# Performance work log

Measured on AMD Instinct MI355X. Metric: run time of the kernel, lower is better.

Reference implementation:

```python
"""Hybrid bidirectional encoder trunk: DEPTH interleaved pre-RMSNorm residual layers.
Layer i uses token mixer (i mod 3) alone:
  A = dense bidirectional grouped-query attention with per-head RMS-normalised q/k and
      2-D axial rotary positions (row = t // GRID_W, column = t % GRID_W), swept in 128-query blocks;
  B = LongNet-style mixture of centred dilated sliding windows (head groups with (window, dilation)
      = (128,1), (512,4), (2048,16)), keys gathered by stride, ALiBi distance penalty, group outputs
      weighted by their softmax denominators;
  C = +-128 windowed grouped-query attention with ALiBi and a learned per-head sink logit, banded blocks.
Every layer is followed by a squared-ReLU MLP (hidden 4*D_MODEL). One final RMSNorm.
Input x: (BATCH, SEQ, D_MODEL) float32. Output: (BATCH, SEQ, D_MODEL).
"""
import jax
import jax.numpy as jnp
from jax import lax

D_MODEL = 1024
BATCH = 8
SEQ = 4096
DEPTH = 4

N_MIXERS = 3
HEAD_DIM = 64
BLOCK_Q = 128
GRID_W = 64
RMS_EPS = 1e-6
D_FF = 4 * D_MODEL
A_HEADS = D_MODEL // HEAD_DIM
A_KV_HEADS = A_HEADS // 4
ROPE_THETA = 10000.0
B_GROUPS = ((128, 1), (512, 4), (2048, 16))
B_HEADS_PER_GROUP = 6
B_KV_PER_GROUP = 2
C_HEADS = D_MODEL // HEAD_DIM
C_KV_HEADS = C_HEADS // 4
C_WINDOW = 128


def rmsnorm(x, gain):
    xf = x.astype(jnp.float32)
    y = xf * lax.rsqrt(jnp.mean(xf * xf, axis=-1, keepdims=True) + RMS_EPS)
    return (y * gain.astype(jnp.float32)).astype(x.dtype)


def alibi_slopes(n_heads):
    return 2.0 ** (-8.0 * jnp.arange(1, n_heads + 1, dtype=jnp.float32) / n_heads)


def stack_blocks(y, batch, seq):
    y = jnp.moveaxis(y, 0, 1)
    return y.reshape((batch, seq) + y.shape[3:])


def axial_rope_angles(seq):
    rows = seq // GRID_W
    row = jnp.repeat(jnp.arange(rows, dtype=jnp.float32), GRID_W)
    col = jnp.tile(jnp.arange(GRID_W, dtype=jnp.float32), rows)
    axis_dim = HEAD_DIM // 2
    inv_freq = ROPE_THETA ** (-jnp.arange(0, axis_dim, 2, dtype=jnp.float32) / axis_dim)
    return row[:, None] * inv_freq, col[:, None] * inv_freq


def rotate(x, ang):
    shape = (ang.shape[0],) + (1,) * (x.ndim - 3) + (ang.shape[1],)
    cos = jnp.cos(ang).reshape(shape).astype(x.dtype)
    sin = jnp.sin(ang).reshape(shape).astype(x.dtype)
    x1, x2 = jnp.split(x, 2, axis=-1)
    return jnp.concatenate([x1 * cos - x2 * sin, x2 * cos + x1 * sin], axis=-1)


def axial_rope(x, ang_row, ang_col):
    half = HEAD_DIM // 2
    return jnp.concatenate([rotate(x[..., :half], ang_row), rotate(x[..., half:], ang_col)], axis=-1)


def mixer_a(h, w_qkv, q_gain, k_gain, w_o):
    b, s, _ = h.shape
    rep = A_HEADS // A_KV_HEADS
    qkv = h @ w_qkv
    q, k, v = jnp.split(qkv, [A_HEADS * HEAD_DIM, (A_HEADS + A_KV_HEADS) * HEAD_DIM], axis=-1)
    q = rmsnorm(q.reshape(b, s, A_KV_HEADS, rep, HEAD_DIM), q_gain)
    k = rmsnorm(k.reshape(b, s, A_KV_HEADS, HEAD_DIM), k_gain)
    v = v.reshape(b, s, A_KV_HEADS, HEAD_DIM)
    ang_row, ang_col = axial_rope_angles(s)
    q = axial_rope(q, ang_row, ang_col) * (HEAD_DIM ** -0.5)
    k = axial_rope(k, ang_row, ang_col)

    def block(i):
        qb = lax.dynamic_slice_in_dim(q, i * BLOCK_Q, BLOCK_Q, axis=1)
        sc = jnp.einsum('bqhgd,bkhd->bhgqk', qb, k).astype(jnp.float32)
        p = jax.nn.softmax(sc, axis=-1).astype(v.dtype)
        o = jnp.einsum('bhgqk,bkhd->bqhgd', p, v)
        return o.reshape(b, BLOCK_Q, A_HEADS * HEAD_DIM)

    o = stack_blocks(lax.map(block, jnp.arange(s // BLOCK_Q)), b, s)
    return o @ w_o


def mixer_b(h, w_qkv, w_o):
    b, s, _ = h.shape
    n_g = len(B_GROUPS)
    rep = B_HEADS_PER_GROUP // B_KV_PER_GROUP
    nq = n_g * B_HEADS_PER_GROUP * HEAD_DIM
    nk = n_g * B_KV_PER_GROUP * HEAD_DIM
    qkv = h @ w_qkv
    q, k, v = jnp.split(qkv, [nq, nq + nk], axis=-1)
    q = q.reshape(b, s, n_g, B_KV_PER_GROUP, rep, HEAD_DIM) * (HEAD_DIM ** -0.5)
    k = k.reshape(b, s, n_g, B_KV_PER_GROUP, HEAD_DIM)
    v = v.reshape(b, s, n_g, B_KV_PER_GROUP, HEAD_DIM)
    slopes = alibi_slopes(n_g * B_HEADS_PER_GROUP).reshape(n_g, B_KV_PER_GROUP, rep)
    outs, lses = [], []
    for g, (window, dil) in enumerate(B_GROUPS):
        n_side = (window // 2) // dil
        offs = jnp.arange(-n_side, n_side + 1) * dil
        bias = -slopes[g][:, :, None, None] * jnp.abs(offs).astype(jnp.float32)
        qg, kg, vg = q[:, :, g], k[:, :, g], v[:, :, g]

        def block(i, qg=qg, kg=kg, vg=vg, offs=offs, bias=bias):
            start = i * BLOCK_Q
            idx = start + jnp.arange(BLOCK_Q)[:, None] + offs[None, :]
            valid = (idx >= 0) & (idx < s)
            idx = jnp.clip(idx, 0, s - 1)
            kb = jnp.take(kg, idx, axis=1)
            vb = jnp.take(vg, idx, axis=1)
            qb = lax.dynamic_slice_in_dim(qg, start, BLOCK_Q, axis=1)
            sc = jnp.einsum('bqhgd,bqnhd->bhgqn', qb, kb).astype(jnp.float32) + bias
            sc = jnp.where(valid, sc, -jnp.inf)
            m = jnp.max(sc, axis=-1, keepdims=True)
            p = jnp.exp(sc - m)
            den = jnp.sum(p, axis=-1, keepdims=True)
            o = jnp.einsum('bhgqn,bqnhd->bqhgd', (p / den).astype(vb.dtype), vb)
            lse = (m + jnp.log(den))[..., 0].transpose(0, 3, 1, 2)
            return o, lse

        o_g, lse_g = lax.map(block, jnp.arange(s // BLOCK_Q))
        outs.append(stack_blocks(o_g, b, s))
        lses.append(stack_blocks(lse_g, b, s))
    alpha = jax.nn.softmax(jnp.stack(lses, axis=2), axis=2)
    o = jnp.stack(outs, axis=2) * alpha[..., None].astype(h.dtype)
    return o.reshape(b, s, nq) @ w_o


def mixer_c(h, w_qkv, sinks, w_o):
    b, s, _ = h.shape
    rep = C_HEADS // C_KV_HEADS
    span = BLOCK_Q + 2 * C_WINDOW
    qkv = h @ w_qkv
    q, k, v = jnp.split(qkv, [C_HEADS * HEAD_DIM, (C_HEADS + C_KV_HEADS) * HEAD_DIM], axis=-1)
    q = q.reshape(b, s, C_KV_HEADS, rep, HEAD_DIM) * (HEAD_DIM ** -0.5)
    pad = ((0, 0), (C_WINDOW, C_WINDOW), (0, 0), (0, 0))
    kp = jnp.pad(k.reshape(b, s, C_KV_HEADS, HEAD_DIM), pad)
    vp = jnp.pad(v.reshape(b, s, C_KV_HEADS, HEAD_DIM), pad)
    slopes = alibi_slopes(C_HEADS).reshape(C_KV_HEADS, rep)[:, :, None, None]
    sink = sinks.astype(jnp.float32).reshape(1, C_KV_HEADS, rep, 1, 1)

    def block(i):
        start = i * BLOCK_Q
        qb = lax.dynamic_slice_in_dim(q, start, BLOCK_Q, axis=1)
        kb = lax.dynamic_slice_in_dim(kp, start, span, axis=1)
        vb = lax.dynamic_slice_in_dim(vp, start, span, axis=1)
        tq = start + jnp.arange(BLOCK_Q)
        tk = start - C_WINDOW + jnp.arange(span)
        dist = jnp.abs(tk[None, :] - tq[:, None])
        valid = (dist <= C_WINDOW) & (tk[None, :] >= 0) & (tk[None, :] < s)
        sc = jnp.einsum('bqhgd,bkhd->bhgqk', qb, kb).astype(jnp.float32)
        sc = jnp.where(valid, sc - slopes * dist.astype(jnp.float32), -jnp.inf)
        logits = jnp.concatenate([sc, jnp.broadcast_to(sink, sc.shape[:-1] + (1,))], axis=-1)
        p = jax.nn.softmax(logits, axis=-1)[..., :-1].astype(vb.dtype)
        o = jnp.einsum('bhgqk,bkhd->bqhgd', p, vb)
        return o.reshape(b, BLOCK_Q, C_HEADS * HEAD_DIM)

    o = stack_blocks(lax.map(block, jnp.arange(s // BLOCK_Q)), b, s)
    return o @ w_o


def squared_relu_mlp(h, w1, w2):
    u = jax.nn.relu(h @ w1)
    return (u * u) @ w2


def setup_inputs(seed: int = 0) -> dict:
    key = jax.random.key(seed)
    ks = iter(jax.random.split(key, 32))
    kinds = [i % N_MIXERS for i in range(DEPTH)]
    n_a, n_b, n_c = kinds.count(0), kinds.count(1), kinds.count(2)

    def dense(k, shape):
        return jax.random.normal(k, shape, jnp.float32) * (shape[-2] ** -0.5)

    def gain(k, shape):
        return 1.0 + 0.05 * jax.random.normal(k, shape, jnp.float32)

    a_cols = (A_HEADS + 2 * A_KV_HEADS) * HEAD_DIM
    b_q = len(B_GROUPS) * B_HEADS_PER_GROUP * HEAD_DIM
    b_cols = b_q + 2 * len(B_GROUPS) * B_KV_PER_GROUP * HEAD_DIM
    c_cols = (C_HEADS + 2 * C_KV_HEADS) * HEAD_DIM
    return {
        "x": jax.random.normal(next(ks), (BATCH, SEQ, D_MODEL), jnp.float32),
        "attn_norm": gain(next(ks), (DEPTH, D_MODEL)),
        "mlp_norm": gain(next(ks), (DEPTH, D_MODEL)),
        "a_w_qkv": dense(next(ks), (n_a, D_MODEL, a_cols)),
        "a_q_gain": gain(next(ks), (n_a, HEAD_DIM)),
        "a_k_gain": gain(next(ks), (n_a, HEAD_DIM)),
        "a_w_o": dense(next(ks), (n_a, A_HEADS * HEAD_DIM, D_MODEL)),
        "b_w_qkv": dense(next(ks), (n_b, D_MODEL, b_cols)),
        "b_w_o": dense(next(ks), (n_b, b_q, D_MODEL)),
        "c_w_qkv": dense(next(ks), (n_c, D_MODEL, c_cols)),
        "c_sinks": 0.5 * jax.random.normal(next(ks), (n_c, C_HEADS), jnp.float32),
        "c_w_o": dense(next(ks), (n_c, C_HEADS * HEAD_DIM, D_MODEL)),
        "mlp_w1": dense(next(ks), (DEPTH, D_MODEL, D_FF)),
        "mlp_w2": dense(next(ks), (DEPTH, D_FF, D_MODEL)),
        "final_norm": gain(next(ks), (D_MODEL,)),
    }


def reference(x, attn_norm, mlp_norm, a_w_qkv, a_q_gain, a_k_gain, a_w_o, b_w_qkv, b_w_o,
              c_w_qkv, c_sinks, c_w_o, mlp_w1, mlp_w2, final_norm):
    h = x
    used = [0, 0, 0]
    for layer in range(DEPTH):
        kind = layer % N_MIXERS
        j = used[kind]
        used[kind] += 1
        hn = rmsnorm(h, attn_norm[layer])
        if kind == 0:
            mix = mixer_a(hn, a_w_qkv[j], a_q_gain[j], a_k_gain[j], a_w_o[j])
        elif kind == 1:
            mix = mixer_b(hn, b_w_qkv[j], b_w_o[j])
        else:
            mix = mixer_c(hn, c_w_qkv[j], c_sinks[j], c_w_o[j])
        h = h + mix
        h = h + squared_relu_mlp(rmsnorm(h, mlp_norm[layer]), mlp_w1[layer], mlp_w2[layer])
    return rmsnorm(h, final_norm)
```

## Files before the change

### kernel.hip

```cpp
#include <hip/hip_runtime.h>
#include <hip/hip_cooperative_groups.h>
#include <cstdio>
#include <cstdint>
namespace cg = cooperative_groups;

namespace pg8 {
#define PG8_LAS __attribute__((address_space(3)))
typedef unsigned short bf16_t;
typedef short bf16x8 __attribute__((ext_vector_type(8)));
typedef float f32x4 __attribute__((ext_vector_type(4)));
typedef unsigned u32x4 __attribute__((ext_vector_type(4)));
constexpr int BM = 256, BK = 64, HALF = 128, HTB = HALF * BK * 2  , STAGE_BYTES = 8 * HTB, NXCD = 8, WGM = 8;

__host__ __device__ __forceinline__ int lds_byte(int r, int c) { const int st = (r >> 4) * 2 + (c >> 5), rr = r & 15, cc = c & 31, ob = rr * 64 + cc * 2; return st * 1024 + (ob ^ (((ob >> 9) & 1) << 5)); }
__host__ __device__ __forceinline__ void stage_rc(int b, int& R, int& C) { const int st = b / 1024, sb = b % 1024, swz = sb ^ (((sb >> 9) & 1) << 5); R = (st >> 1) * 16 + swz / 64; C = (st & 1) * 32 + (swz % 64) / 2; }
__host__ __device__ __forceinline__ int perm32(int rho) { const int n = rho >> 4, i = rho & 15; return 8 * (i >> 2) + 4 * n + (i & 3); }

struct Unit { int pm, pn; };
struct Gemm { const bf16_t* A; const bf16_t* Bt; int M, N, K; };

struct StaticOrder {
    int nM, nN, nwg, G, c;
    __host__ __device__ void init(int M, int N, int G_, int c_) { nM = M / BM; nN = N / BM; nwg = nM * nN; G = G_; c = c_; }
    __host__ __device__ bool next(int i, Unit& u) const {
// ... 258 lines not shown
        PG8_WAIT_V(6); PG8_BAR;
    }
    for (;;) {
        const bool has_next = S.next(ui + 1, nxt);
        const char* nA = has_next ? (const char*)g.A + (size_t)nxt.pm * tstep : cA; const char* nB = has_next ? (const char*)g.Bt + (size_t)nxt.pn * tstep : cB;
        for (int t = 0; t < nt; t += 2) {
            const bool last = (t == nt - 2);
            const char* a1 = cA + (size_t)(t + 1) * kstep;
            const char* a2 = last ? nA : cA + (size_t)(t + 2) * kstep; const char* b2 = last ? nB : cB + (size_t)(t + 2) * kstep;
            const char* a3 = a2 + kstep; const char* b3 = b2 + kstep;
            if (last && has_next) S.a_ready(nxt);
            if constexpr (SP2) {
            PG8_LDB(B0, 0, 0); PG8_LDB(B1, 0, 1); PG8_SCHED; PG8_LDA(At, 0, 0); PG8_STAGE(PG8_SA(1, 1), a1 + hstep, voffA);
            PG8_WAIT_V(8); PG8_WAIT_L(0); PG8_BAR; PG8_MMA(0, 0, At, B0); PG8_MMA(0, 1, At, B1); PG8_BAR; PG8_SCHED;
            PG8_LDA(At, 0, 1); PG8_STAGE(PG8_SB(0, 0), b2, voffB); PG8_STAGE(PG8_SB(0, 1), b2 + hstep, voffB); PG8_STAGE(PG8_SA(0, 0), a2, voffA);
            PG8_WAIT_V(8); PG8_WAIT_L(0); PG8_BAR; PG8_MMA(1, 0, At, B0); PG8_MMA(1, 1, At, B1); PG8_BAR; PG8_SCHED;
            PG8_LDB(B0, 1, 0); PG8_LDB(B1, 1, 1); PG8_SCHED; PG8_LDA(At, 1, 0); PG8_STAGE(PG8_SA(0, 1), a2 + hstep, voffA);
            PG8_WAIT_V(8); PG8_WAIT_L(0); PG8_BAR; PG8_MMA(0, 0, At, B0); PG8_MMA(0, 1, At, B1); PG8_BAR; PG8_SCHED;
            PG8_LDA(At, 1, 1); PG8_STAGE(PG8_SB(1, 0), b3, voffB); PG8_STAGE(PG8_SB(1, 1), b3 + hstep, voffB); PG8_STAGE(PG8_SA(1, 0), a3, voffA);
            PG8_WAIT_V(8); PG8_WAIT_L(0); PG8_BAR; PG8_MMA(1, 0, At, B0); PG8_MMA(1, 1, At, B1); PG8_BAR; PG8_SCHED;
            } else {
            PG8_LDB(B0, 0, 0); PG8_SCHED; PG8_LDA(At, 0, 0); PG8_STAGE(PG8_SA(1, 1), a1 + hstep, voffA);
            PG8_WAIT_L(8); PG8_BAR; PG8_WAIT_L(0); PG8_MMA(0, 0, At, B0); PG8_BAR; PG8_SCHED;
            PG8_LDB(B1, 0, 1); PG8_STAGE(PG8_SB(0, 0), b2, voffB);
            PG8_BAR; PG8_WAIT_L(0); PG8_MMA(0, 1, At, B1); PG8_BAR;
            PG8_LDA(At, 0, 1); PG8_STAGE(PG8_SA(0, 0), a2, voffA);
            PG8_BAR; PG8_WAIT_L(0); PG8_MMA(1, 0, At, B0); PG8_BAR; PG8_SCHED;
            PG8_STAGE(PG8_SB(0, 1), b2 + hstep, voffB);
            PG8_WAIT_V(6); PG8_BAR; PG8_MMA(1, 1, At, B1); PG8_BAR;
            PG8_LDB(B0, 1, 0); PG8_SCHED; PG8_LDA(At, 1, 0); PG8_STAGE(PG8_SA(0, 1), a2 + hstep, voffA);
            PG8_WAIT_L(8); PG8_BAR; PG8_WAIT_L(0); PG8_MMA(0, 0, At, B0); PG8_BAR; PG8_SCHED;
            PG8_LDB(B1, 1, 1); PG8_STAGE(PG8_SB(1, 0), b3, voffB);
            PG8_BAR; PG8_WAIT_L(0); PG8_MMA(0, 1, At, B1); PG8_BAR;
            PG8_LDA(At, 1, 1); PG8_STAGE(PG8_SA(1, 0), a3, voffA);
            PG8_BAR; PG8_WAIT_L(0); PG8_MMA(1, 0, At, B0); PG8_BAR; PG8_SCHED;
            PG8_STAGE(PG8_SB(1, 1), b3 + hstep, voffB);
            PG8_WAIT_V(6); PG8_BAR; PG8_MMA(1, 1, At, B1); PG8_BAR;
            }
        }
        if constexpr (ALIGN_EPI) { if (wr == 0) PG8_BAR; }
        if constexpr (!Epi::AFTER_DRAIN) { E(acc, cur, wr, wc, fr, fq); S.done(cur); }
        if (!has_next) break;
#pragma unroll
        for (int a = 0; a < 2; ++a)
#pragma unroll
            for (int b = 0; b < 2; ++b)
#pragma unroll
                for (int m = 0; m < 4; ++m)
#pragma unroll
                    for (int n = 0; n < 2; ++n) acc[a][b][m][n] = (f32x4){0.f, 0.f, 0.f, 0.f};
        cur = nxt; cA = nA; cB = nB; ++ui;
        if constexpr (ALIGN_EPI) { if (wr == 1) PG8_BAR; }
    }
    PG8_WAIT_V(0);
    if constexpr (!ALIGN_EPI) { if (wr == 0) PG8_BAR; }
    PG8_BAR;
    if constexpr (Epi::AFTER_DRAIN) { E.fused(acc, cur, wr, wc, fr, fq, lds, wid, lane); S.done(cur); }
#undef PG8_SA
#undef PG8_SB
#undef PG8_STAGE
#undef PG8_LDA
#undef PG8_LDB
#undef PG8_MMA
#undef PG8_WAIT_V
#undef PG8_WAIT_L
#undef PG8_BAR
#undef PG8_SCHED
}
}
using namespace pg8;
using pg8::bf16_t; using pg8::bf16x8; using pg8::f32x4; using pg8::u32x4; using pg8::cvt_pk_bf16;
#define LAS __attribute__((address_space(3)))
typedef float f32x16 __attribute__((ext_vector_type(16)));
typedef unsigned u32x2 __attribute__((ext_vector_type(2)));
#define LDS_WAIT() asm volatile("s_waitcnt lgkmcnt(0)" ::: "memory")
typedef float f32x2_t __attribute__((ext_vector_type(2)));
typedef __bf16 bf16x2_t __attribute__((ext_vector_type(2)));
__device__ __forceinline__ unsigned cvtpk_s(float lo, float hi) { f32x2_t v = {lo, hi}; bf16x2_t b = __builtin_convertvector(v, bf16x2_t); return __builtin_bit_cast(unsigned, b); }

constexpr size_t WE_QKV0 = 0, WE_QKV1 = WE_QKV0 + 1536 * 1024, WE_QKV2 = WE_QKV1 + 2048 * 1024, WE_QKV3 = WE_QKV2 + 1536 * 1024;
constexpr size_t WE_WO0 = WE_QKV3 + 1536 * 1024, WE_WO1 = WE_WO0 + 1024 * 1024, WE_WO2 = WE_WO1 + 1024 * 1152, WE_WO3 = WE_WO2 + 1024 * 1024;
constexpr size_t WE_W1 = WE_WO3 + 1024 * 1024, WE_W2 = WE_W1 + 4 * (size_t)4096 * 1024, WE_END = WE_W2 + 4 * (size_t)4096 * 1024;
static_assert(WS_W + WE_END * 2 <= WS_HB, "weights fit");

struct Params { const float* in[15]; float* out; unsigned char* ws; };

__device__ __forceinline__ float wave_sum(float v) {
#pragma unroll
    for (int o = 1; o < 64; o <<= 1) v += __shfl_xor(v, o);
    return v;
}

__device__ __forceinline__ void tr_item(const float* __restrict__ W, int K, int N, int Npad, bf16_t* WT, const float* __restrict__ gain, int mode, int nheads, int nperm, LAS float* scr, int item, int lane) {
    const int nblk = Npad >> 5, kb = item / nblk, nb = item - kb * nblk, k0 = 64 * kb, R0 = 32 * nb;
    int src0 = R0; bool valid = true, perm = false;
    if (mode == 1) { const int pn = R0 >> 8, c = R0 & 255, bj = c >> 7, wc = (c >> 5) & 3, hcol = 4 * pn + wc; valid = hcol < nheads; perm = hcol < nperm; src0 = hcol * 64 + 32 * bj; }
#pragma unroll 8
    for (int i = 0; i < 32; ++i) {
        const int kk = 2 * i + (lane >> 5);
        float w = 0.f;
        if (valid) { w = W[(size_t)(k0 + kk) * N + src0 + (lane & 31)]; if (gain) w *= gain[k0 + kk]; }
        scr[kk * 33 + (lane & 31)] = w;
    }
    LDS_WAIT();
    const int c8 = lane & 7;
#pragma unroll
    for (int jj = 0; jj < 4; ++jj) {
        const int e = (lane >> 3) + 8 * jj;
        const int se = perm ? (16 * ((e >> 2) & 1) + 4 * (e >> 3) + (e & 3)) : e;
        const LAS float* s = scr + (8 * c8) * 33 + se;
        u32x4 o; o.x = cvt_pk_bf16(s[0 * 33], s[1 * 33]); o.y = cvt_pk_bf16(s[2 * 33], s[3 * 33]); o.z = cvt_pk_bf16(s[4 * 33], s[5 * 33]); o.w = cvt_pk_bf16(s[6 * 33], s[7 * 33]);
        *(u32x4*)(WT + (size_t)(R0 + e) * K + k0 + 8 * c8) = o;
    }
    LDS_WAIT();
}

__device__ __forceinline__ void prologue(const Params& p, LAS unsigned char* lds, int gw, int NGW, int wave, int lane) {
    float* ss = (float*)(p.ws + WS_SSP);
    bf16_t* WB = (bf16_t*)(p.ws + WS_W);
    LAS float* scr = (LAS float*)(lds + wave * 16384);
    const float* attn_norm = p.in[1]; const float* mlp_norm = p.in[2];
    constexpr int I_QA = 16 * (1536 / 32), I_QB = 16 * (2048 / 32), I_WO = 16 * 32, I_WOB = 18 * 32, I_W1 = 16 * 128, I_W2 = 64 * 32;
    constexpr int NITEMS = 3 * I_QA + I_QB + 3 * I_WO + I_WOB + 4 * I_W1 + 4 * I_W2;
    for (int it = gw; it < NITEMS; it += NGW) {
        int r = it;
        if (r < I_QA) { tr_item(p.in[3], 1024, 1536, 1536, WB + WE_QKV0, attn_norm + 0 * DM, 1, 24, 20, scr, r, lane); continue; } r -= I_QA;
        if (r < I_QB) { tr_item(p.in[7], 1024, 1920, 2048, WB + WE_QKV1, attn_norm + 1 * DM, 1, 30, 0, scr, r, lane); continue; } r -= I_QB;
        if (r < I_QA) { tr_item(p.in[9], 1024, 1536, 1536, WB + WE_QKV2, attn_norm + 2 * DM, 1, 24, 0, scr, r, lane); continue; } r -= I_QA;
        if (r < I_QA) { tr_item(p.in[3] + (size_t)1024 * 1536, 1024, 1536, 1536, WB + WE_QKV3, attn_norm + 3 * DM, 1, 24, 20, scr, r, lane); continue; } r -= I_QA;
        if (r < I_WO) { tr_item(p.in[6], 1024, 1024, 1024, WB + WE_WO0, nullptr, 0, 0, 0, scr, r, lane); continue; } r -= I_WO;
        if (r < I_WOB) { tr_item(p.in[8], 1152, 1024, 1024, WB + WE_WO1, nullptr, 0, 0, 0, scr, r, lane); continue; } r -= I_WOB;
        if (r < I_WO) { tr_item(p.in[11], 1024, 1024, 1024, WB + WE_WO2, nullptr, 0, 0, 0, scr, r, lane); continue; } r -= I_WO;
        if (r < I_WO) { tr_item(p.in[6] + (size_t)1024 * 1024, 1024, 1024, 1024, WB + WE_WO3, nullptr, 0, 0, 0, scr, r, lane); continue; } r -= I_WO;
        if (r < 4 * I_W1) { const int l = r / I_W1; tr_item(p.in[12] + (size_t)l * 1024 * 4096, 1024, 4096, 4096, WB + WE_W1 + (size_t)l * 4096 * 1024, mlp_norm + l * DM, 0, 0, 0, scr, r - l * I_W1, lane); continue; } r -= 4 * I_W1;
        { const int l = r / I_W2; tr_item(p.in[13] + (size_t)l * 4096 * 1024, 4096, 1024, 1024, WB + WE_W2 + (size_t)l * 4096 * 1024, nullptr, 0, 0, 0, scr, r - l * I_W2, lane); }
    }
    const float* x = p.in[0]; bf16_t* hb = (bf16_t*)(p.ws + WS_HB);
    for (int m = gw; m < MTOK; m += NGW) {
        const f32x4* xr = (const f32x4*)(x + (size_t)m * DM) + lane;
        f32x4 v[4]; float s = 0.f;
#pragma unroll
        for (int j = 0; j < 4; ++j) { v[j] = xr[64 * j]; s += (v[j].x * v[j].x + v[j].y * v[j].y) + (v[j].z * v[j].z + v[j].w * v[j].w); }
        s = wave_sum(s);
        u32x2* o8 = (u32x2*)(hb + (size_t)m * DM) + lane;
#pragma unroll
        for (int j = 0; j < 4; ++j) { u32x2 w; w.x = cvt_pk_bf16(v[j].x, v[j].y); w.y = cvt_pk_bf16(v[j].z, v[j].w); o8[64 * j] = w; }
        if (lane < 16) ss[(size_t)m * 16 + lane] = (lane == 0) ? s : 0.f;
    }
}

constexpr int AT_ROWB = 144, AT_TILEB = 64 * AT_ROWB, AT_BUFB = 2 * AT_TILEB;
template <int MODE> __device__ __forceinline__ void attn_phase(LAS unsigned char* lds, const bf16_t* __restrict__ Qg, const bf16_t* __restrict__ Kg, const bf16_t* __restrict__ Vg, bf16_t* Og, float* LSE, const float* __restrict__ sinks) {
    int tid_ = threadIdx.x; asm volatile("" : "+v"(tid_));
    const int tid = tid_, lane = tid & 63, wave = __builtin_amdgcn_readfirstlane(tid >> 6), r32 = lane & 31, hi = lane >> 5;
    constexpr int NQ = (MODE == 0) ? 2 : 1;
    constexpr int QU = 256 * NQ;
    constexpr int NUNITS = (MODE == 1) ? 3 * 768 : 2048 / NQ;
    constexpr int HQ = (MODE == 1) ? 6 : 16, HKV = (MODE == 1) ? 2 : 4, WIN = (MODE == 1) ? 64 : 128, OPITCH = (MODE == 1) ? 1152 : 1024;
    const int srow = tid >> 3, schunk = tid & 7;
    const unsigned sdst = (unsigned)(srow * AT_ROWB + schunk * 16);
    for (int un = blockIdx.x; un < NUNITS; un += gridDim.x) {
        int g = 0, vb, hq, qb;
        if (MODE == 1) { g = un / 768; const int r = un - g * 768; const int nqbs = 4 - 2 * g;   qb = r & ((1 << nqbs) - 1); const int r2 = r >> nqbs; hq = r2 % 6; vb = r2 / 6; }
        else if (MODE == 0) { qb = un & 7; hq = (un >> 3) & 15; vb = un >> 7; }
        else { qb = un & 15; hq = (un >> 4) & 15; vb = un >> 8; }
        const int gsh = 2 * g, lsh = 12 - gsh, L = 1 << lsh;
        const int kvh = (MODE == 1) ? hq / 3 : hq >> 2;
        const int q0 = qb * QU, qw = q0 + 32 * NQ * wave;
        const size_t gq = (MODE == 1) ? (size_t)g * ((size_t)NBATCH * 6 * SEQ * 64) : 0, gk = (MODE == 1) ? (size_t)g * ((size_t)NBATCH * 2 * SEQ * 64) : 0;
        bf16x8 qf[NQ][4];
#pragma unroll
        for (int j = 0; j < NQ; ++j) {
            const bf16_t* qp = Qg + gq + ((((size_t)(vb * HQ + hq)) << lsh) + qw + 32 * j + r32) * 64 + 8 * hi;
#pragma unroll
            for (int s = 0; s < 4; ++s) qf[j][s] = *(const bf16x8*)(qp + 16 * s);
        }
        const bf16_t* kbase = Kg + gk + (((size_t)(vb * HKV + kvh)) << lsh) * 64;
        const bf16_t* vbase = Vg + gk + ((((size_t)(vb * HKV + kvh)) * 64) << lsh);
        int lo = 0, hiT = L >> 6;
        if (MODE != 0) { lo = (q0 - WIN) >> 6; if (lo < 0) lo = 0; int h2 = ((q0 + 255 + WIN) >> 6) + 1; if (h2 < hiT) hiT = h2; }
        float slope2 = 0.f;
        if (MODE == 1) slope2 = exp2f(-8.0f * (float)(g * 6 + hq + 1) / 18.0f) * (float)(1 << gsh) * LOG2E;
        if (MODE == 2) slope2 = exp2f(-8.0f * (float)(hq + 1) / 16.0f) * LOG2E;
        float mrun[NQ], lrun[NQ];
        f32x16 oacc[NQ][2];
#pragma unroll
        for (int j = 0; j < NQ; ++j) {
            mrun[j] = NEG_BIG; lrun[j] = 0.f;
            if (MODE == 2) { mrun[j] = sinks[hq] * LOG2E; lrun[j] = (hi == 0) ? 1.f : 0.f; }
#pragma unroll
            for (int i = 0; i < 16; ++i) { oacc[j][0][i] = 0.f; oacc[j][1][i] = 0.f; }
        }
        u32x4 kreg, vreg;
        kreg = *(const u32x4*)(kbase + (size_t)lo * 4096 + tid * 8);
        vreg = *(const u32x4*)(vbase + ((size_t)srow << lsh) + lo * 64 + schunk * 8);
        *(LAS u32x4*)(lds + sdst) = kreg; *(LAS u32x4*)(lds + AT_TILEB + sdst) = vreg;
        __syncthreads();
        for (int kt = lo; kt < hiT; ++kt) {
            const int buf = (kt - lo) & 1;
            const bool more = (kt + 1 < hiT);
            if (more) {
                kreg = *(const u32x4*)(kbase + (size_t)(kt + 1) * 4096 + tid * 8);
                vreg = *(const u32x4*)(vbase + ((size_t)srow << lsh) + (kt + 1) * 64 + schunk * 8);
            }
            bool active = true;
            if (MODE != 0) active = !((64 * kt + 63 < qw - WIN) || (64 * kt > qw + 31 + WIN));
            if (active) {
                const LAS unsigned char* kl = lds + buf * AT_BUFB;
                const LAS unsigned char* vl = kl + AT_TILEB;
                f32x16 sacc[NQ][2];
#pragma unroll
                for (int kb = 0; kb < 2; ++kb) {
#pragma unroll
                    for (int j = 0; j < NQ; ++j)
#pragma unroll
                        for (int i = 0; i < 16; ++i) sacc[j][kb][i] = 0.f;
#pragma unroll
                    for (int s = 0; s < 4; ++s) {
                        const bf16x8 kf = *(const LAS bf16x8*)(kl + (32 * kb + r32) * AT_ROWB + (2 * s + hi) * 16);
#pragma unroll
                        for (int j = 0; j < NQ; ++j) sacc[j][kb] = __builtin_amdgcn_mfma_f32_32x32x16_bf16(kf, qf[j][s], sacc[j][kb], 0, 0, 0);
                    }
                }
                bf16x8 pf[NQ][2][2];
#pragma unroll
                for (int j = 0; j < NQ; ++j) {
                    if (MODE != 0) {
                        const float fd0 = (float)(64 * kt + 4 * hi - (qw + r32));
#pragma unroll
                        for (int kb = 0; kb < 2; ++kb)
#pragma unroll
                            for (int i = 0; i < 16; ++i) {
                                const float dist = fabsf(fd0 + (float)(32 * kb + 8 * (i >> 2) + (i & 3)));
                                sacc[j][kb][i] = (dist <= (float)WIN) ? (sacc[j][kb][i] - slope2 * dist) : NEG_BIG;
                            }
                    }
                    float mx = sacc[j][0][0];
#pragma unroll
                    for (int i = 1; i < 16; ++i) mx = fmaxf(mx, sacc[j][0][i]);
#pragma unroll
                    for (int i = 0; i < 16; ++i) mx = fmaxf(mx, sacc[j][1][i]);
                    mx = fmaxf(mx, __shfl_xor(mx, 32));
                    if (__builtin_amdgcn_ballot_w64(mx > mrun[j]) != 0ull) {
                        const float mnew = fmaxf(mrun[j], mx);
                        const float alpha = __builtin_amdgcn_exp2f(mrun[j] - mnew);
                        mrun[j] = mnew;
                        lrun[j] *= alpha;
#pragma unroll
                        for (int i = 0; i < 16; ++i) { oacc[j][0][i] *= alpha; oacc[j][1][i] *= alpha; }
                    }
                    const float mcur = mrun[j];
                    float ps = 0.f;
#pragma unroll
                    for (int kb = 0; kb < 2; ++kb)
#pragma unroll
                        for (int i = 0; i < 16; ++i) { const float pv = __builtin_amdgcn_exp2f(sacc[j][kb][i] - mcur); sacc[j][kb][i] = pv; ps += pv; }
                    lrun[j] += ps;
#pragma unroll
                    for (int kb = 0; kb < 2; ++kb)
#pragma unroll
                        for (int hh = 0; hh < 2; ++hh) {
                            u32x4 w; w.x = cvtpk_s(sacc[j][kb][8 * hh + 0], sacc[j][kb][8 * hh + 1]); w.y = cvtpk_s(sacc[j][kb][8 * hh + 2], sacc[j][kb][8 * hh + 3]);
                            w.z = cvtpk_s(sacc[j][kb][8 * hh + 4], sacc[j][kb][8 * hh + 5]); w.w = cvtpk_s(sacc[j][kb][8 * hh + 6], sacc[j][kb][8 * hh + 7]);
                            pf[j][kb][hh] = __builtin_bit_cast(bf16x8, w);
                        }
                }
#pragma unroll
                for (int db = 0; db < 2; ++db)
#pragma unroll
                    for (int kb = 0; kb < 2; ++kb)
#pragma unroll
                        for (int hh = 0; hh < 2; ++hh) {
                            const bf16x8 vf = *(const LAS bf16x8*)(vl + (32 * db + r32) * AT_ROWB + (2 * (2 * kb + hh) + hi) * 16);
#pragma unroll
                            for (int j = 0; j < NQ; ++j) oacc[j][db] = __builtin_amdgcn_mfma_f32_32x32x16_bf16(vf, pf[j][kb][hh], oacc[j][db], 0, 0, 0);
                        }
            }
            if (more) {
                LAS unsigned char* nb = lds + (buf ^ 1) * AT_BUFB;
                *(LAS u32x4*)(nb + sdst) = kreg; *(LAS u32x4*)(nb + AT_TILEB + sdst) = vreg;
            }
            __syncthreads();
        }
#pragma unroll
        for (int j = 0; j < NQ; ++j) {
            const float ltot = lrun[j] + __shfl_xor(lrun[j], 32);
            const float inv = 1.0f / ltot;
            int row, hglob;
            if (MODE == 1) { const int dmask = (1 << gsh) - 1; const int b = vb >> gsh, rr = vb & dmask; row = b * SEQ + rr + ((qw + r32) << gsh); hglob = g * 6 + hq; }
            else { row = vb * SEQ + qw + 32 * j + r32; hglob = hq; }
            bf16_t* op = Og + (size_t)row * OPITCH + hglob * 64 + 4 * hi;
#pragma unroll
            for (int db = 0; db < 2; ++db)
#pragma unroll
                for (int q4 = 0; q4 < 4; ++q4) {
                    u32x2 w; w.x = cvtpk_s(oacc[j][db][4 * q4 + 0] * inv, oacc[j][db][4 * q4 + 1] * inv); w.y = cvtpk_s(oacc[j][db][4 * q4 + 2] * inv, oacc[j][db][4 * q4 + 3] * inv);
                    *(u32x2*)(op + 32 * db + 8 * q4) = w;
                }
            if (MODE == 1) { if (hi == 0) LSE[(size_t)row * 18 + hglob] = mrun[j] + __builtin_amdgcn_logf(ltot); }
        }
    }
}

__device__ __forceinline__ void mixb_fix(bf16_t* Og, const float* LSE, int gw, int NGW, int lane) {
    asm volatile("" : "+v"(lane));
    for (int m = gw; m < MTOK; m += NGW) {
        const float* ls = LSE + (size_t)m * 18;
#pragma unroll
        for (int c3 = 0; c3 < 3; ++c3) {
            const int c = lane + 64 * c3;
            if (c < 144) {
                const int head = c >> 3, g = head / 6, kr = head - 6 * g;
                const float l0 = ls[kr], l1 = ls[6 + kr], l2 = ls[12 + kr];
                const float mx = fmaxf(l0, fmaxf(l1, l2));
                const float e0 = exp2f(l0 - mx), e1 = exp2f(l1 - mx), e2 = exp2f(l2 - mx);
                const float a = ((g == 0) ? e0 : (g == 1) ? e1 : e2) / (e0 + e1 + e2);
                u32x4* pp = (u32x4*)(Og + (size_t)m * 1152) + c;
                u32x4 w = *pp;
                unsigned ww[4] = {w.x, w.y, w.z, w.w};
#pragma unroll
                for (int k = 0; k < 4; ++k) { const float f0 = __builtin_bit_cast(float, ww[k] << 16) * a, f1 = __builtin_bit_cast(float, ww[k] & 0xffff0000u) * a; ww[k] = cvt_pk_bf16(f0, f1); }
                w.x = ww[0]; w.y = ww[1]; w.z = ww[2]; w.w = ww[3];
                *pp = w;
            }
        }
    }
}

#define XB_TMO      128
#define XB_XCNT(j)  (256  + 64 * (j))
#define XB_XSUB(j)  (1280 + 64 * (j))
#define XB_XGEN(j)  (2304 + 64 * (j))
#define XB_TOP      3328
#define XB_TOPGEN   3392
#define XCD_BAR_WORDS 3456
#define XB_SPIN_CAP (1u << 18)

__device__ __forceinline__ unsigned xb_ld(unsigned* p)              { return __hip_atomic_load(p, __ATOMIC_RELAXED, __HIP_MEMORY_SCOPE_AGENT); }
__device__ __forceinline__ unsigned xb_add(unsigned* p, unsigned v) { return __hip_atomic_fetch_add(p, v, __ATOMIC_RELAXED, __HIP_MEMORY_SCOPE_AGENT); }
__device__ __forceinline__ unsigned xb_xcc_id() { return (unsigned)__builtin_amdgcn_s_getreg((3 << 11) | 20) & 0xFu; }
#define XB_SPIN(cond, bar) do { unsigned _sp = 0; while (cond) { __builtin_amdgcn_s_sleep(1); \
    if ((++_sp & 255u) == 0u) { if (xb_ld(&(bar)[XB_TMO])) break; if (_sp > XB_SPIN_CAP) { atomicAdd(&(bar)[XB_TMO], 1u); break; } } } } while (0)

struct XcdBarrier {
    unsigned* bar; unsigned x;
    volatile LAS unsigned* st;
};

__device__ __forceinline__ XcdBarrier xcd_barrier_post(unsigned* bar, volatile LAS unsigned* st) {
    XcdBarrier b; b.bar = bar; b.x = xb_xcc_id(); b.st = st;
    if (threadIdx.x == 0) (void)xb_add(&bar[XB_XCNT(b.x)], 1u);
    return b;
}
__device__ __forceinline__ void xcd_barrier_complete(unsigned* bar, unsigned x, unsigned& nloc, unsigned& nx) {
    const unsigned G = gridDim.x * gridDim.y * gridDim.z;
    unsigned sum, cnt, mine, sp = 0u;
    for (;;) {
        sum = 0u; cnt = 0u; mine = 0u;
#pragma unroll
        for (unsigned j = 0; j < 16; ++j) { const unsigned c = xb_ld(&bar[XB_XCNT(j)]); sum += c; cnt += (c > 0u) ? 1u : 0u; mine = (j == x) ? c : mine; }
        if (sum == G) break;
        __builtin_amdgcn_s_sleep(1);
        if ((++sp & 255u) == 0u) { if (xb_ld(&bar[XB_TMO])) break; if (sp > XB_SPIN_CAP) { atomicAdd(&bar[XB_TMO], 1u); break; } }
    }
    nloc = mine > 0u ? mine : 1u; nx = cnt > 0u ? cnt : 1u;
}

__device__ __forceinline__ void xcd_barrier(const XcdBarrier& b) {
    asm volatile("s_waitcnt vmcnt(0)" ::: "memory");
    __syncthreads();
    if (threadIdx.x == 0) {
        unsigned* bar = b.bar;
        __builtin_amdgcn_s_waitcnt(0);
        unsigned nloc = b.st[0], nx = b.st[1];
        if (nloc == 0u) { xcd_barrier_complete(bar, b.x, nloc, nx); b.st[0] = nloc; b.st[1] = nx; }
        const unsigned old = xb_add(&bar[XB_XSUB(b.x)], 1u);
        const unsigned gen = old / nloc;
        if (old + 1u == (gen + 1u) * nloc) {
            __builtin_amdgcn_fence(__ATOMIC_RELEASE, "agent");
            asm volatile("s_waitcnt vmcnt(0)" ::: "memory");
            const unsigned og = xb_add(&bar[XB_TOP], 1u);
            const unsigned tg = og / nx;
            if (og + 1u == (tg + 1u) * nx) xb_add(&bar[XB_TOPGEN], 1u);
            else XB_SPIN(xb_ld(&bar[XB_TOPGEN]) == tg, bar);
            __builtin_amdgcn_fence(__ATOMIC_ACQUIRE, "agent");
            xb_add(&bar[XB_XGEN(b.x)], 1u);
            asm volatile("s_waitcnt vmcnt(0)" ::: "memory");
        } else {
            XB_SPIN(xb_ld(&bar[XB_XGEN(b.x)]) == gen, bar);
            __builtin_amdgcn_fence(__ATOMIC_ACQUIRE, "agent");
            asm volatile("s_waitcnt vmcnt(0)" ::: "memory");
        }
    }
    __syncthreads();
}

__device__ __forceinline__ void fill_rstd(LAS unsigned char* lds, const pg8::StaticOrder& S, const float* ssp) {
    LAS float* rs = (LAS float*)(lds + LDS_RSTD);
    int tid = threadIdx.x; asm volatile("" : "+v"(tid));
    for (int i0 = 0; i0 < 8; i0 += 2) {
        pg8::Unit u; const int i = i0 + (tid >> 8);
        if (S.next(i, u)) rs[i * 256 + (tid & 255)] = __builtin_amdgcn_rsqf(row_ss(ssp, u.pm * 256 + (tid & 255)) * (1.0f / DM) + RMS_EPS);
    }
    __syncthreads();
}

__global__ void __launch_bounds__(512, 2) fwd_kernel(Params p) {
    extern __shared__ __attribute__((aligned(16))) unsigned char lds_raw[];
    LAS unsigned char* lds = (LAS unsigned char*)lds_raw;
    cg::grid_group grid = cg::this_grid();
    volatile LAS unsigned* xst = (volatile LAS unsigned*)(lds + LDS_BYTES - 64);
    if (threadIdx.x < 2) xst[threadIdx.x] = 0u;
    __syncthreads();
    XcdBarrier xbar = xcd_barrier_post((unsigned*)(p.ws + WS_BAR), xst);
    {
        LAS float* rope = (LAS float*)(lds + LDS_ROPE); LAS float* gl = (LAS float*)(lds + LDS_GAIN);
        for (int i = threadIdx.x; i < 1024; i += 512) { const int pos = i >> 4, f = i & 15; const float ang = (float)pos * exp2f(-(float)f * 0.83048202372184059f); rope[2 * i] = cosf(ang); rope[2 * i + 1] = sinf(ang); }
        if (threadIdx.x < 256) { const int i = threadIdx.x, ja = i >> 7, qk = (i >> 6) & 1, d = i & 63; gl[i] = (qk == 0 ? p.in[4] : p.in[5])[ja * 64 + d]; }
    }
#define GRID_SYNC() do { asm volatile("s_waitcnt vmcnt(0) lgkmcnt(0)" ::: "memory"); grid.sync(); asm volatile("buffer_inv sc1\n\ts_waitcnt vmcnt(0)" ::: "memory"); GRID_SYNC2(); } while (0)
#define XBAR_SYNC() do { xcd_barrier(xbar); asm volatile("buffer_inv sc1\n\ts_waitcnt vmcnt(0)" ::: "memory"); } while (0)
#ifdef PROBE_DUP_SYNC
#define GRID_SYNC2() do { grid.sync(); asm volatile("buffer_inv sc1\n\ts_waitcnt vmcnt(0)" ::: "memory"); } while (0)
#else
#define GRID_SYNC2() do { } while (0)
#endif
    const int tid = threadIdx.x, lane = tid & 63, wave = __builtin_amdgcn_readfirstlane(tid >> 6);
    const int G = gridDim.x, gw = blockIdx.x * 8 + wave, NGW = G * 8;
    unsigned char* ws = p.ws;
#define WSP() ({ unsigned char* q_ = ws; asm volatile("" : "+s"(q_)); q_; })
#define SSP(i) ((float*)(WSP() + WS_SSP) + (size_t)(i) * MTOK * 16)
#define LSE_ ((float*)(WSP() + WS_LSE))
#define WB_ ((bf16_t*)(WSP() + WS_W))
#define HB_ ((bf16_t*)(WSP() + WS_HB))
#define U_ ((bf16_t*)(WSP() + WS_U))
#define Qb_ ((bf16_t*)(WSP() + WS_Q))
#define Kb_ ((bf16_t*)(WSP() + WS_K))
#define Vb_ ((bf16_t*)(WSP() + WS_VT))
#define Ob_ ((bf16_t*)(WSP() + WS_O))
    float* h = p.out;

#ifndef PHMASK
#define PHMASK 0xffff
#endif
    if (PHMASK & 1) prologue(p, lds, gw, NGW, wave, lane);
#ifdef PROBE_DUP_PRO
    __syncthreads(); prologue(p, lds, gw, NGW, wave, lane);
#endif
    GRID_SYNC();

#pragma unroll 1
    for (int layer = 0; layer < 4; ++layer) {
        const int kind = (layer == 3) ? 0 : layer;
        const int ja = (layer == 3) ? 1 : 0;
        const size_t weq = (layer == 0) ? WE_QKV0 : (layer == 1) ? WE_QKV1 : (layer == 2) ? WE_QKV2 : WE_QKV3;
        const size_t weo = (layer == 0) ? WE_WO0 : (layer == 1) ? WE_WO1 : (layer == 2) ? WE_WO2 : WE_WO3;
        if (kind == 0 && (PHMASK & 2)) {
            pg8::Gemm g{HB_, WB_ + weq, MTOK, 1536, DM}; pg8::StaticOrder S; S.init(MTOK, 1536, G, (int)blockIdx.x);
            fill_rstd(lds, S, SSP(2 * layer));
            pg8::EpiQKV<0> E{WSP(), lds, ja, 0};
            pg8::gemm_phase<pg8::EpiQKV<0>, pg8::StaticOrder, true, true>(lds, g, S, E);
        } else if (kind == 1 && (PHMASK & 4)) {
            pg8::Gemm g{HB_, WB_ + weq, MTOK, 2048, DM}; pg8::StaticOrder S; S.init(MTOK, 2048, G, (int)blockIdx.x);
            fill_rstd(lds, S, SSP(2 * layer));
            pg8::EpiQKV<1> E{WSP(), lds, 0, 0};
            pg8::gemm_phase<pg8::EpiQKV<1>, pg8::StaticOrder, true, true>(lds, g, S, E);
        } else if (kind == 2 && (PHMASK & 8)) {
            pg8::Gemm g{HB_, WB_ + weq, MTOK, 1536, DM}; pg8::StaticOrder S; S.init(MTOK, 1536, G, (int)blockIdx.x);
            fill_rstd(lds, S, SSP(2 * layer));
            pg8::EpiQKV<2> E{WSP(), lds, 0, 0};
            pg8::gemm_phase<pg8::EpiQKV<2>, pg8::StaticOrder, true, true>(lds, g, S, E);
        }
        XBAR_SYNC();
        if (kind == 0) { if (PHMASK & 16) attn_phase<0>(lds, Qb_, Kb_, Vb_, Ob_, LSE_, nullptr);
#ifdef PROBE_DUP_A
            __syncthreads(); attn_phase<0>(lds, Qb_, Kb_, Vb_, Ob_, LSE_, nullptr);
#endif
        }
        else if (kind == 1) { if (PHMASK & 32) attn_phase<1>(lds, Qb_, Kb_, Vb_, Ob_, LSE_, nullptr);
#ifdef PROBE_DUP_BC
            __syncthreads(); attn_phase<1>(lds, Qb_, Kb_, Vb_, Ob_, LSE_, nullptr);
#endif
            XBAR_SYNC(); mixb_fix(Ob_, LSE_, gw, NGW, lane); }
        else { if (PHMASK & 64) attn_phase<2>(lds, Qb_, Kb_, Vb_, Ob_, LSE_, p.in[10]);
#ifdef PROBE_DUP_BC
            __syncthreads(); attn_phase<2>(lds, Qb_, Kb_, Vb_, Ob_, LSE_, p.in[10]);
#endif
        }
        XBAR_SYNC();
        if (PHMASK & 128) {
            const int Ko = (kind == 1) ? 1152 : 1024;
            pg8::Gemm g{Ob_, WB_ + weo, MTOK, DM, Ko}; pg8::StaticOrder S; S.init(MTOK, DM, G, (int)blockIdx.x);
            pg8::EpiRes E{(layer == 0) ? p.in[0] : (const float*)h, h, HB_, SSP(2 * layer + 1)};
            pg8::gemm_phase<pg8::EpiRes, pg8::StaticOrder, true, true>(lds, g, S, E);
        }
        XBAR_SYNC();
        if (PHMASK & 256) {
            pg8::Gemm g{HB_, WB_ + WE_W1 + (size_t)layer * 4096 * 1024, MTOK, DFF, DM}; pg8::StaticOrder S; S.init(MTOK, DFF, G, (int)blockIdx.x);
            fill_rstd(lds, S, SSP(2 * layer + 1));
            pg8::EpiMlp1 E{lds, U_, 0};
            pg8::gemm_phase<pg8::EpiMlp1, pg8::StaticOrder, true, true>(lds, g, S, E);
#ifdef PROBE_DUP_MLP1
            __syncthreads(); pg8::gemm_phase<pg8::EpiMlp1, pg8::StaticOrder, true, true>(lds, g, S, E);
#endif
        }
        XBAR_SYNC();
        if (PHMASK & 512) {
            pg8::Gemm g{U_, WB_ + WE_W2 + (size_t)layer * 4096 * 1024, MTOK, DM, DFF}; pg8::StaticOrder S; S.init(MTOK, DM, G, (int)blockIdx.x);
            pg8::EpiRes E{h, h, HB_, SSP(2 * layer + 2)};
            pg8::gemm_phase<pg8::EpiRes, pg8::StaticOrder, true, true>(lds, g, S, E);
        }
        XBAR_SYNC();
    }
    {
        const float* fg = p.in[14]; const float* ss8 = SSP(8);
        int lane2 = lane; asm volatile("" : "+v"(lane2));
        for (int m = gw; m < MTOK; m += NGW) {
            const float rstd = __builtin_amdgcn_rsqf(row_ss(ss8, m) * (1.0f / DM) + RMS_EPS);
            f32x4* hr = (f32x4*)(h + (size_t)m * DM) + lane2;
#pragma unroll
            for (int j = 0; j < 4; ++j) { const f32x4 gg = ((const f32x4*)fg)[64 * j + lane2]; f32x4 v = hr[64 * j]; v = v * rstd * gg; hr[64 * j] = v; }
        }
    }
}

extern "C" void kernel_launch(void* const* d_in, const int* in_sizes, int n_in, void* d_out, int out_size, void* d_ws, size_t ws_size, hipStream_t stream) {
    static int grid = 0;
    if (grid == 0) {
        if (n_in != 15 || out_size != MTOK * DM || ws_size < WS_END) { fprintf(stderr, "kernel_launch: unexpected shapes (n_in %d out %d ws %zu)\n", n_in, out_size, ws_size); grid = -1; return; }
        int dev = 0, cus = 0, per_cu = 0;
        hipGetDevice(&dev);
        hipDeviceGetAttribute(&cus, hipDeviceAttributeMultiprocessorCount, dev);
        if (hipFuncSetAttribute((const void*)fwd_kernel, hipFuncAttributeMaxDynamicSharedMemorySize, LDS_BYTES) != hipSuccess) { fprintf(stderr, "kernel_launch: hipFuncSetAttribute failed\n"); grid = -1; return; }
        if (hipOccupancyMaxActiveBlocksPerMultiprocessor(&per_cu, (const void*)fwd_kernel, 512, LDS_BYTES) != hipSuccess || per_cu < 1) { fprintf(stderr, "kernel_launch: occupancy query gave %d\n", per_cu); per_cu = 1; }
        (void)hipGetLastError();
        grid = cus * per_cu;
    }
    if (grid < 0) return;
    if (hipMemsetAsync((char*)d_ws + WS_BAR, 0, 16384, stream) != hipSuccess) { fprintf(stderr, "kernel_launch: hipMemsetAsync failed\n"); return; }
    Params p{};
    for (int i = 0; i < 15; ++i) p.in[i] = (const float*)d_in[i];
    p.out = (float*)d_out; p.ws = (unsigned char*)d_ws;
    void* args[] = {&p};
    hipError_t e = hipLaunchCooperativeKernel((const void*)fwd_kernel, dim3(grid), dim3(512), args, LDS_BYTES, stream);
    if (e != hipSuccess) fprintf(stderr, "cooperative launch failed: %s (grid %d)\n", hipGetErrorString(e), grid);
}
```

Baseline: 5.520 ms.

## Add max-free dense attention fast path gated by runtime q/k gain bound

Adds a dense attention variant for mixer A that skips the online-softmax running max and rescaling. It relies on q and k being RMS-normalised with bounded gains, so logits stay within a safe exp range. At runtime the kernel bounds the logits from the maximum absolute q/k gain and falls back to the original path when the bound exceeds a threshold. The new path also pipelines K/V tiles through LDS with a delayed PV multiply. Separately, the lane index is recomputed on demand rather than kept live across the kernel, to ease register pressure.

After: 5.233 ms. -5.2%, faster.

```diff
diff --git a/kernel.hip b/kernel.hip
--- a/kernel.hip
+++ b/kernel.hip
@@ -584,6 +584,121 @@
     }
 }
 
+__device__ __forceinline__ void attn_dense_fast(LAS unsigned char* lds, const bf16_t* __restrict__ Qg, const bf16_t* __restrict__ Kg, const bf16_t* __restrict__ Vg, bf16_t* Og) {
+    int tid_ = threadIdx.x; asm volatile("" : "+v"(tid_));
+    const int tid = tid_, lane = tid & 63, wave = __builtin_amdgcn_readfirstlane(tid >> 6), r32 = lane & 31, hi = lane >> 5;
+    constexpr int NQ = 2, NUNITS = 1024, NT = SEQ / 64;
+    constexpr int VRING = 2 * AT_TILEB;
+    const int srow = tid >> 3, schunk = tid & 7;
+    const unsigned sdst = (unsigned)(srow * AT_ROWB + schunk * 16);
+    { unsigned z = 0u; asm volatile("" : "+v"(z));
+      for (int i = tid; i < 3 * AT_TILEB / 16; i += 512) *(LAS u32x4*)(lds + VRING + i * 16) = (u32x4){z, z, z, z}; }
+    __syncthreads();
+    for (int un = blockIdx.x; un < NUNITS; un += gridDim.x) {
+        const int qb = un & 7, hq = (un >> 3) & 15, vb = un >> 7, kvh = hq >> 2;
+        const int qw = qb * 512 + 64 * wave;
+        bf16x8 qf[NQ][4];
+#pragma unroll
+        for (int j = 0; j < NQ; ++j) {
+            const bf16_t* qp = Qg + ((size_t)(vb * 16 + hq) * SEQ + qw + 32 * j + r32) * 64 + 8 * hi;
+#pragma unroll
+            for (int s = 0; s < 4; ++s) qf[j][s] = *(const bf16x8*)(qp + 16 * s);
+        }
+        const char* kbu = (const char*)(Kg + (size_t)(vb * 4 + kvh) * SEQ * 64);
+        const char* vbu = (const char*)(Vg + (size_t)(vb * 4 + kvh) * 64 * SEQ);
+        const unsigned kof = (unsigned)tid * 16u, vof = (unsigned)(srow * SEQ + schunk * 8) * 2u;
+        float lsum[NQ]; f32x16 oacc[NQ][2]; bf16x8 pfp[NQ][2][2];
+#pragma unroll
+        for (int j = 0; j < NQ; ++j) {
+            lsum[j] = 0.f;
+#pragma unroll
+            for (int i = 0; i < 16; ++i) { oacc[j][0][i] = 0.f; oacc[j][1][i] = 0.f; }
+#pragma unroll
+            for (int kb = 0; kb < 2; ++kb)
+#pragma unroll
+                for (int hh = 0; hh < 2; ++hh) pfp[j][kb][hh] = (bf16x8){0, 0, 0, 0, 0, 0, 0, 0};
+        }
+        u32x4 kreg = *(const u32x4*)(kbu + kof), vreg = *(const u32x4*)(vbu + vof);
+        *(LAS u32x4*)(lds + sdst) = kreg; *(LAS u32x4*)(lds + VRING + sdst) = vreg;
+        __syncthreads();
+        int vprev = VRING + 2 * AT_TILEB, vcur = VRING, vnext = VRING + AT_TILEB;
+#pragma unroll 1
+        for (int kt = 0; kt < NT; ++kt) {
+            const int tn = (kt + 1 < NT) ? kt + 1 : kt;
+            kreg = *(const u32x4*)(kbu + (size_t)tn * 8192 + kof);
+            vreg = *(const u32x4*)(vbu + (size_t)tn * 128 + vof);
+            const LAS unsigned char* kl = lds + (kt & 1) * AT_TILEB;
+            const LAS unsigned char* vl = lds + vprev;
+#pragma unroll
+            for (int kb = 0; kb < 2; ++kb) {
+                f32x16 sacc[NQ];
+#pragma unroll
+                for (int j = 0; j < NQ; ++j)
+#pragma unroll
+                    for (int i = 0; i < 16; ++i) sacc[j][i] = 0.f;
+#pragma unroll
+                for (int s = 0; s < 4; ++s) {
+                    const bf16x8 kf = *(const LAS bf16x8*)(kl + (32 * kb + r32) * AT_ROWB + (2 * s + hi) * 16);
+#pragma unroll
+                    for (int j = 0; j < NQ; ++j) sacc[j] = __builtin_amdgcn_mfma_f32_32x32x16_bf16(kf, qf[j][s], sacc[j], 0, 0, 0);
+                }
+#pragma unroll
+                for (int hh = 0; hh < 2; ++hh)
+#pragma unroll
+                    for (int db = 0; db < 2; ++db) {
+                        const bf16x8 vf = *(const LAS bf16x8*)(vl + (32 * db + r32) * AT_ROWB + (2 * (2 * kb + hh) + hi) * 16);
+#pragma unroll
+                        for (int j = 0; j < NQ; ++j) oacc[j][db] = __builtin_amdgcn_mfma_f32_32x32x16_bf16(vf, pfp[j][kb][hh], oacc[j][db], 0, 0, 0);
+                    }
+#pragma unroll
+                for (int j = 0; j < NQ; ++j) {
+                    float ps = 0.f;
+#pragma unroll
+                    for (int i = 0; i < 16; ++i) { const float pv = __builtin_amdgcn_exp2f(sacc[j][i]); sacc[j][i] = pv; ps += pv; }
+                    lsum[j] += ps;
+#pragma unroll
+                    for (int hh = 0; hh < 2; ++hh) {
+                        u32x4 w; w.x = cvtpk_s(sacc[j][8 * hh + 0], sacc[j][8 * hh + 1]); w.y = cvtpk_s(sacc[j][8 * hh + 2], sacc[j][8 * hh + 3]);
+                        w.z = cvtpk_s(sacc[j][8 * hh + 4], sacc[j][8 * hh + 5]); w.w = cvtpk_s(sacc[j][8 * hh + 6], sacc[j][8 * hh + 7]);
+                        pfp[j][kb][hh] = __builtin_bit_cast(bf16x8, w);
+                    }
+                }
+            }
+            *(LAS u32x4*)(lds + ((kt + 1) & 1) * AT_TILEB + sdst) = kreg; *(LAS u32x4*)(lds + vnext + sdst) = vreg;
+            { const int tmp = vprev; vprev = vcur; vcur = vnext; vnext = tmp; }
+            __syncthreads();
+        }
+        {
+            const LAS unsigned char* vl = lds + vprev;
+#pragma unroll
+            for (int db = 0; db < 2; ++db)
+#pragma unroll
+                for (int kb = 0; kb < 2; ++kb)
+#pragma unroll
+                    for (int hh = 0; hh < 2; ++hh) {
+                        const bf16x8 vf = *(const LAS bf16x8*)(vl + (32 * db + r32) * AT_ROWB + (2 * (2 * kb + hh) + hi) * 16);
+#pragma unroll
+                        for (int j = 0; j < NQ; ++j) oacc[j][db] = __builtin_amdgcn_mfma_f32_32x32x16_bf16(vf, pfp[j][kb][hh], oacc[j][db], 0, 0, 0);
+                    }
+        }
+        __syncthreads();
+#pragma unroll
+        for (int j = 0; j < NQ; ++j) {
+            const float ltot = lsum[j] + __shfl_xor(lsum[j], 32);
+            const float inv = 1.0f / ltot;
+            const int row = vb * SEQ + qw + 32 * j + r32;
+            bf16_t* op = Og + (size_t)row * 1024 + hq * 64 + 4 * hi;
+#pragma unroll
+            for (int db = 0; db < 2; ++db)
+#pragma unroll
+                for (int q4 = 0; q4 < 4; ++q4) {
+                    u32x2 w; w.x = cvtpk_s(oacc[j][db][4 * q4 + 0] * inv, oacc[j][db][4 * q4 + 1] * inv); w.y = cvtpk_s(oacc[j][db][4 * q4 + 2] * inv, oacc[j][db][4 * q4 + 3] * inv);
+                    *(u32x2*)(op + 32 * db + 8 * q4) = w;
+                }
+        }
+    }
+}
+
 __device__ __forceinline__ void mixb_fix(bf16_t* Og, const float* LSE, int gw, int NGW, int lane) {
     asm volatile("" : "+v"(lane));
     for (int m = gw; m < MTOK; m += NGW) {
@@ -707,7 +822,8 @@
 #else
 #define GRID_SYNC2() do { } while (0)
 #endif
-    const int tid = threadIdx.x, lane = tid & 63, wave = __builtin_amdgcn_readfirstlane(tid >> 6);
+    const int wave = __builtin_amdgcn_readfirstlane((int)threadIdx.x >> 6);
+#define LANE() ({ int l_ = (int)threadIdx.x & 63; asm volatile("" : "+v"(l_)); l_; })
     const int G = gridDim.x, gw = blockIdx.x * 8 + wave, NGW = G * 8;
     unsigned char* ws = p.ws;
 #define WSP() ({ unsigned char* q_ = ws; asm volatile("" : "+s"(q_)); q_; })
@@ -725,9 +841,9 @@
 #ifndef PHMASK
 #define PHMASK 0xffff
 #endif
-    if (PHMASK & 1) prologue(p, lds, gw, NGW, wave, lane);
+    if (PHMASK & 1) prologue(p, lds, gw, NGW, wave, LANE());
 #ifdef PROBE_DUP_PRO
-    __syncthreads(); prologue(p, lds, gw, NGW, wave, lane);
+    __syncthreads(); prologue(p, lds, gw, NGW, wave, LANE());
 #endif
     GRID_SYNC();
 
@@ -754,7 +870,15 @@
             pg8::gemm_phase<pg8::EpiQKV<2>, pg8::StaticOrder, true, true>(lds, g, S, E);
         }
         XBAR_SYNC();
-        if (kind == 0) { if (PHMASK & 16) attn_phase<0>(lds, Qb_, Kb_, Vb_, Ob_, LSE_, nullptr);
+        if (kind == 0) {
+            const LAS float* gl = (const LAS float*)(lds + LDS_GAIN) + ja * 128;
+            int lane3 = threadIdx.x & 63; asm volatile("" : "+v"(lane3));
+            float gq = fabsf(gl[lane3]), gk = fabsf(gl[64 + lane3]);
+#pragma unroll
+            for (int o = 1; o < 64; o <<= 1) { gq = fmaxf(gq, __shfl_xor(gq, o)); gk = fmaxf(gk, __shfl_xor(gk, o)); }
+            const bool fastp = __builtin_amdgcn_readfirstlane((QSCALE * 64.0f * gq * gk <= 60.0f) ? 1 : 0) != 0;
+            if (fastp) { if (PHMASK & 16) attn_dense_fast(lds, Qb_, Kb_, Vb_, Ob_); }
+            else if (PHMASK & 16) attn_phase<0>(lds, Qb_, Kb_, Vb_, Ob_, LSE_, nullptr);
 #ifdef PROBE_DUP_A
             __syncthreads(); attn_phase<0>(lds, Qb_, Kb_, Vb_, Ob_, LSE_, nullptr);
 #endif
@@ -763,7 +887,7 @@
 #ifdef PROBE_DUP_BC
             __syncthreads(); attn_phase<1>(lds, Qb_, Kb_, Vb_, Ob_, LSE_, nullptr);
 #endif
-            XBAR_SYNC(); mixb_fix(Ob_, LSE_, gw, NGW, lane); }
+            XBAR_SYNC(); mixb_fix(Ob_, LSE_, gw, NGW, LANE()); }
         else { if (PHMASK & 64) attn_phase<2>(lds, Qb_, Kb_, Vb_, Ob_, LSE_, p.in[10]);
 #ifdef PROBE_DUP_BC
             __syncthreads(); attn_phase<2>(lds, Qb_, Kb_, Vb_, Ob_, LSE_, p.in[10]);
@@ -796,7 +920,7 @@
     }
     {
         const float* fg = p.in[14]; const float* ss8 = SSP(8);
-        int lane2 = lane; asm volatile("" : "+v"(lane2));
+        const int lane2 = LANE();
         for (int m = gw; m < MTOK; m += NGW) {
             const float rstd = __builtin_amdgcn_rsqf(row_ss(ss8, m) * (1.0f / DM) + RMS_EPS);
             f32x4* hr = (f32x4*)(h + (size_t)m * DM) + lane2;
```
